# Performance work log

Hardware: AMD Instinct MI355X
Metric: run time of the kernel (lower is better)

## Reference

```python
"""Hybrid decoder block: forgetting attention (FoX) and differential attention run as parallel
branches on one sandwich-normalised input, merged by per-channel sigmoid gates, inside a
Conformer-style macaron pair of half-step SwiGLU FFNs. 16 learned meta tokens are prepended
before the first layer and dropped at the end.

Inputs:  x (BATCH, SEQ, D_MODEL) float32, meta_tokens (N_META, D_MODEL), per-layer weights
         stacked along a leading DEPTH axis.
Output:  (BATCH, SEQ, D_MODEL).
"""
import math, functools
import jax, jax.numpy as jnp
from jax import lax

D_MODEL = 4096
BATCH = 4
SEQ = 4096
DEPTH = 1

N_META = 16
Q_BLOCK = 128
FOX_HEADS = 16
FOX_HEAD_DIM = 128
DIFF_HEADS = 8
DIFF_HEAD_DIM = 128
D_FF = 11008
RMS_EPS = 1e-6
ALIBI_MAX_BIAS = 8.0

FOX_WIDTH = FOX_HEADS * FOX_HEAD_DIM
DIFF_QK_WIDTH = DIFF_HEADS * 2 * DIFF_HEAD_DIM
DIFF_V_WIDTH = DIFF_HEADS * 2 * DIFF_HEAD_DIM
IN_SPLITS = [FOX_WIDTH, 2 * FOX_WIDTH, 3 * FOX_WIDTH, 3 * FOX_WIDTH + FOX_HEADS,
             3 * FOX_WIDTH + FOX_HEADS + DIFF_QK_WIDTH,
             3 * FOX_WIDTH + FOX_HEADS + 2 * DIFF_QK_WIDTH,
             3 * FOX_WIDTH + FOX_HEADS + 2 * DIFF_QK_WIDTH + DIFF_V_WIDTH,
             3 * FOX_WIDTH + FOX_HEADS + 2 * DIFF_QK_WIDTH + DIFF_V_WIDTH + D_MODEL]
IN_COLS = IN_SPLITS[-1] + D_MODEL


def rms_norm(x, g):
    xf = x.astype(jnp.float32)
    y = xf * lax.rsqrt(jnp.mean(xf * xf, axis=-1, keepdims=True) + RMS_EPS)
    return (y * g.astype(jnp.float32)).astype(x.dtype)


def swiglu(x, w_gate, w_up, w_down):
    return (jax.nn.silu(x @ w_gate) * (x @ w_up)) @ w_down


def sweep_query_blocks(block_fn, q_args):
    """Apply block_fn(q_block_args, t_q) to the meta-token block (positions 0..N_META-1) and then
    to each Q_BLOCK-sized block of real positions; q_args are (B, L, ...) per-query arrays."""
    L = q_args[0].shape[1]
    n_blocks = (L - N_META) // Q_BLOCK
    meta_out = block_fn(tuple(a[:, :N_META] for a in q_args), jnp.arange(N_META, dtype=jnp.int32))

    def to_blocks(a):
        a = a[:, N_META:]
        a = a.reshape(a.shape[0], n_blocks, Q_BLOCK, *a.shape[2:])
        return jnp.moveaxis(a, 1, 0)

    t_real = N_META + jnp.arange(n_blocks * Q_BLOCK, dtype=jnp.int32).reshape(n_blocks, Q_BLOCK)
    real_out = lax.map(lambda xs: block_fn(xs[0], xs[1]),
                       (tuple(to_blocks(a) for a in q_args), t_real))
    real_out = jnp.moveaxis(real_out, 0, 1)
    real_out = real_out.reshape(real_out.shape[0], n_blocks * Q_BLOCK, *real_out.shape[3:])
    return jnp.concatenate([meta_out, real_out], axis=1)


def fox_block(q_args, t_q, k, v, c_k):
    """Forgetting attention for one query block.
    q (B,n,H,dh), c_q (B,n,H) cumulative log-forget at queries; k,v (B,L,H,dh); c_k (B,L,H)."""
    q, c_q = q_args
    k_pos = jnp.arange(k.shape[1], dtype=jnp.int32)
    s = jnp.einsum('bqhd,bkhd->bhqk', q, k, preferred_element_type=jnp.float32) * (FOX_HEAD_DIM ** -0.5)
    s = s + jnp.swapaxes(c_q, 1, 2)[..., None] - jnp.swapaxes(c_k, 1, 2)[:, :, None, :]
    causal = t_q[:, None] >= k_pos[None, :]
    s = jnp.where(causal, s, -jnp.inf)
    p = jax.nn.softmax(s, axis=-1).astype(v.dtype)
    return jnp.einsum('bhqk,bkhd->bqhd', p, v)


def diff_block(q_args, t_q, k, v, lam, slopes):
    """Differential attention with ALiBi for one query block.
    q (B,n,H,2,d); k (B,L,H,2,d); v (B,L,H,2d); lam scalar; slopes (H,)."""
    (q,) = q_args
    k_pos = jnp.arange(k.shape[1], dtype=jnp.int32)
    s = jnp.einsum('bqhcd,bkhcd->bhcqk', q, k, preferred_element_type=jnp.float32) * (DIFF_HEAD_DIM ** -0.5)
    dist = (t_q[:, None] - k_pos[None, :]).astype(jnp.float32)
    s = s - slopes[None, :, None, None, None] * dist[None, None, None]
    causal = t_q[:, None] >= k_pos[None, :]
    s = jnp.where(causal, s, -jnp.inf)
    p = jax.nn.softmax(s, axis=-1)
    a = p[:, :, 0] - lam * p[:, :, 1]
    return jnp.einsum('bhqk,bkhd->bqhd', a.astype(v.dtype), v)


def hybrid_mixer(u, w_in, b_forget, lambda_q1, lambda_k1, lambda_q2, lambda_k2, diff_subln_g,
                 w_o_fox, w_o_diff, w_out, lambda_init):
    B, L, _ = u.shape
    proj = u @ w_in
    fq, fk, fv, f_logit, dq, dk, dv, g_fox, g_diff = jnp.split(proj, IN_SPLITS, axis=-1)

    fq = fq.reshape(B, L, FOX_HEADS, FOX_HEAD_DIM)
    fk = fk.reshape(B, L, FOX_HEADS, FOX_HEAD_DIM)
    fv = fv.reshape(B, L, FOX_HEADS, FOX_HEAD_DIM)
    log_f = jax.nn.log_sigmoid(f_logit.astype(jnp.float32) + b_forget.astype(jnp.float32))
    c = jnp.cumsum(log_f, axis=1)
    fox_out = sweep_query_blocks(functools.partial(fox_block, k=fk, v=fv, c_k=c), (fq, c))

    dq = dq.reshape(B, L, DIFF_HEADS, 2, DIFF_HEAD_DIM)
    dk = dk.reshape(B, L, DIFF_HEADS, 2, DIFF_HEAD_DIM)
    dv = dv.reshape(B, L, DIFF_HEADS, 2 * DIFF_HEAD_DIM)
    f32 = jnp.float32
    lam = (jnp.exp(jnp.sum(lambda_q1.astype(f32) * lambda_k1.astype(f32)))
           - jnp.exp(jnp.sum(lambda_q2.astype(f32) * lambda_k2.astype(f32))) + lambda_init)
    slopes = jnp.exp2(-ALIBI_MAX_BIAS * jnp.arange(1, DIFF_HEADS + 1, dtype=f32) / DIFF_HEADS)
    diff_out = sweep_query_blocks(functools.partial(diff_block, k=dk, v=dv, lam=lam, slopes=slopes), (dq,))
    diff_out = rms_norm(diff_out, diff_subln_g) * (1.0 - lambda_init)

    y_fox = fox_out.reshape(B, L, FOX_WIDTH) @ w_o_fox
    y_diff = diff_out.reshape(B, L, DIFF_V_WIDTH) @ w_o_diff
    merged = jax.nn.sigmoid(g_fox) * y_fox + jax.nn.sigmoid(g_diff) * y_diff
    return merged @ w_out


def setup_inputs(seed: int = 0) -> dict:
    key = jax.random.key(seed)
    ks = jax.random.split(key, 24)
    f32 = jnp.float32

    def dense(k, shape):
        return jax.random.normal(k, shape, f32) * (shape[-2] ** -0.5)

    def gain(k, n):
        return 1.0 + 0.01 * jax.random.normal(k, (DEPTH, n), f32)

    return {
        "x": jax.random.normal(ks[0], (BATCH, SEQ, D_MODEL), f32),
        "meta_tokens": jax.random.normal(ks[1], (N_META, D_MODEL), f32),
        "ff1_pre_g": gain(ks[2], D_MODEL),
        "ff1_w_gate": dense(ks[3], (DEPTH, D_MODEL, D_FF)),
        "ff1_w_up": dense(ks[4], (DEPTH, D_MODEL, D_FF)),
        "ff1_w_down": dense(ks[5], (DEPTH, D_FF, D_MODEL)),
        "ff1_post_g": gain(ks[6], D_MODEL),
        "mix_pre_g": gain(ks[7], D_MODEL),
        "w_in": dense(ks[8], (DEPTH, D_MODEL, IN_COLS)),
        "b_forget": jax.random.uniform(ks[9], (DEPTH, FOX_HEADS), f32, 1.0, 3.0),
        "lambda_q1": 0.1 * jax.random.normal(ks[10], (DEPTH, DIFF_HEAD_DIM), f32),
        "lambda_k1": 0.1 * jax.random.normal(ks[11], (DEPTH, DIFF_HEAD_DIM), f32),
        "lambda_q2": 0.1 * jax.random.normal(ks[12], (DEPTH, DIFF_HEAD_DIM), f32),
        "lambda_k2": 0.1 * jax.random.normal(ks[13], (DEPTH, DIFF_HEAD_DIM), f32),
        "diff_subln_g": gain(ks[14], 2 * DIFF_HEAD_DIM),
        "w_o_fox": dense(ks[15], (DEPTH, FOX_WIDTH, D_MODEL)),
        "w_o_diff": dense(ks[16], (DEPTH, DIFF_V_WIDTH, D_MODEL)),
        "w_out": dense(ks[17], (DEPTH, D_MODEL, D_MODEL)),
        "mix_post_g": gain(ks[18], D_MODEL),
        "ff2_pre_g": gain(ks[19], D_MODEL),
        "ff2_w_gate": dense(ks[20], (DEPTH, D_MODEL, D_FF)),
        "ff2_w_up": dense(ks[21], (DEPTH, D_MODEL, D_FF)),
        "ff2_w_down": dense(ks[22], (DEPTH, D_FF, D_MODEL)),
        "ff2_post_g": gain(ks[23], D_MODEL),
    }


def reference(x, meta_tokens, ff1_pre_g, ff1_w_gate, ff1_w_up, ff1_w_down, ff1_post_g,
              mix_pre_g, w_in, b_forget, lambda_q1, lambda_k1, lambda_q2, lambda_k2, diff_subln_g,
              w_o_fox, w_o_diff, w_out, mix_post_g,
              ff2_pre_g, ff2_w_gate, ff2_w_up, ff2_w_down, ff2_post_g):
    B = x.shape[0]
    meta = jnp.broadcast_to(meta_tokens.astype(x.dtype)[None], (B, N_META, x.shape[-1]))
    h = jnp.concatenate([meta, x], axis=1)
    for layer in range(DEPTH):
        lambda_init = 0.8 - 0.6 * math.exp(-0.3 * layer)
        h = h + 0.5 * rms_norm(swiglu(rms_norm(h, ff1_pre_g[layer]), ff1_w_gate[layer],
                                      ff1_w_up[layer], ff1_w_down[layer]), ff1_post_g[layer])
        mix = hybrid_mixer(rms_norm(h, mix_pre_g[layer]), w_in[layer], b_forget[layer],
                           lambda_q1[layer], lambda_k1[layer], lambda_q2[layer], lambda_k2[layer],
                           diff_subln_g[layer], w_o_fox[layer], w_o_diff[layer], w_out[layer],
                           lambda_init)
        h = h + rms_norm(mix, mix_post_g[layer])
        h = h + 0.5 * rms_norm(swiglu(rms_norm(h, ff2_pre_g[layer]), ff2_w_gate[layer],
                                      ff2_w_up[layer], ff2_w_down[layer]), ff2_post_g[layer])
    return h[:, N_META:]
```

## Files before the change

### kernel.hip

```cpp
#include <hip/hip_runtime.h>
#include <cstdio>
#include <cstdint>
#ifndef EPI_NT
#define EPI_NT 1
#endif
#ifndef PG8_PRIO
#define PG8_PRIO 3
#endif
namespace pg8 {
#define PG8_LAS __attribute__((address_space(3)))
typedef unsigned short bf16_t;
typedef short bf16x8 __attribute__((ext_vector_type(8)));
typedef float f32x4 __attribute__((ext_vector_type(4)));
typedef unsigned u32x4 __attribute__((ext_vector_type(4)));
constexpr int BM = 256, BK = 64, HALF = 128, HTB = HALF * BK * 2  , STAGE_BYTES = 8 * HTB, NXCD = 8, WGM = 8;

__host__ __device__ __forceinline__ int lds_byte(int r, int c) { const int st = (r >> 4) * 2 + (c >> 5), rr = r & 15, cc = c & 31, ob = rr * 64 + cc * 2; return st * 1024 + (ob ^ (((ob >> 9) & 1) << 5)); }
__host__ __device__ __forceinline__ void stage_rc(int b, int& R, int& C) { const int st = b / 1024, sb = b % 1024, swz = sb ^ (((sb >> 9) & 1) << 5); R = (st >> 1) * 16 + swz / 64; C = (st & 1) * 32 + (swz % 64) / 2; }
__host__ __device__ __forceinline__ int perm32(int rho) { const int n = rho >> 4, i = rho & 15; return 8 * (i >> 2) + 4 * n + (i & 3); }

struct Unit { int pm, pn; };
struct Gemm { const bf16_t* A; const bf16_t* Bt; int M, N, K, lda, ldb; int pshA = 30, pshB = 30; size_t pstrA = 0, pstrB = 0; };

struct StaticOrder {
// ... 130 lines not shown
struct EpiGateOut {
    static constexpr bool PERM = true, AFTER_DRAIN = false, ROWSCALE = false;
    bf16_t* O; const bf16_t* G;
    __device__ __forceinline__ void operator()(const f32x4 (&acc)[2][2][4][2], const Unit& u, int wr, int wc, int fr, int fq, const PG8_LAS float*) const {
        const int row0 = u.pm * BM + wr * 64 + fr; const int col0 = u.pn * BM + wc * 32 + 8 * fq;
#pragma unroll
        for (int ai = 0; ai < 2; ++ai)
#pragma unroll
            for (int m = 0; m < 4; ++m) { const size_t row = (size_t)(row0 + ai * HALF + m * 16);
#pragma unroll
                for (int bj = 0; bj < 2; ++bj) { const int col = col0 + bj * HALF;
                    const u32x4 gw = *(const u32x4*)(G + row * 8192 + 4096 + col);
                    f32x4 v0 = acc[ai][bj][m][0], v1 = acc[ai][bj][m][1];
                    v0[0] *= sigm(bf_lo(gw.x)); v0[1] *= sigm(bf_hi(gw.x)); v0[2] *= sigm(bf_lo(gw.y)); v0[3] *= sigm(bf_hi(gw.y));
                    v1[0] *= sigm(bf_lo(gw.z)); v1[1] *= sigm(bf_hi(gw.z)); v1[2] *= sigm(bf_lo(gw.w)); v1[3] *= sigm(bf_hi(gw.w));
                    u32x4 w; w.x = cvt_pk_bf16(v0[0], v0[1]); w.y = cvt_pk_bf16(v0[2], v0[3]); w.z = cvt_pk_bf16(v1[0], v1[1]); w.w = cvt_pk_bf16(v1[2], v1[3]);
                    *(u32x4*)(O + row * 4096 + col) = w; } }
    }
};

typedef int i32x4 __attribute__((ext_vector_type(4)));
typedef int i32x8 __attribute__((ext_vector_type(8)));
__device__ __forceinline__ i32x8 cat8(bf16x8 a, bf16x8 b) { const i32x4 x = __builtin_bit_cast(i32x4, a), y = __builtin_bit_cast(i32x4, b); return __builtin_shufflevector(x, y, 0, 1, 2, 3, 4, 5, 6, 7); }
template <class Epi, class Sched, bool ALIGN_EPI, class Mid = MidNone, bool F8 = false>
__device__ __forceinline__ void gemm_phase(PG8_LAS unsigned char* lds, const int tid, const Gemm g, const Sched& S, const Epi& E, const Mid MH = Mid{}) {
    const int wid = __builtin_amdgcn_readfirstlane(tid >> 6), lane = tid & 63, wr = wid >> 2, wc = wid & 3, fr = lane & 15, fq = lane >> 4;
    const int K = g.K, nt = K / BK;
    unsigned voffA[2], voffB[2];
#pragma unroll
    for (int i = 0; i < 2; ++i) { int R, C; stage_rc(tid * 16 + i * 8192, R, C); const int Rb = Epi::PERM ? ((R & ~31) + perm32(R & 31)) : R;
        voffA[i] = (unsigned)(R * g.lda + C) * 2u; voffB[i] = (unsigned)(Rb * g.ldb + C) * 2u; }
    const size_t kstep = (size_t)(BK * 2);
    const size_t hstepA = (size_t)HALF * g.lda * 2, hstepB = (size_t)HALF * g.ldb * 2;
    const size_t tstepA = 2 * hstepA, tstepB = 2 * hstepB;
    const unsigned ldsw = (unsigned)wid * 1024u;
    const int aoff = lds_byte(wr * 64 + fr, fq * 8), boff = lds_byte(wc * 32 + fr, fq * 8);
#define PG8_SA(b, h) (((b) * 2 + (h)) * HTB)
#define PG8_SB(b, h) ((4 + (b) * 2 + (h)) * HTB)
#define PG8_STAGE(bufoff, gbase, voff) do { _Pragma("unroll") for (int _i = 0; _i < 2; ++_i) \
        __builtin_amdgcn_global_load_lds((const unsigned*)((const char*)(gbase) + (voff)[_i]), (PG8_LAS unsigned*)(lds + (bufoff) + ldsw + _i * 8192), 16, 0, 0); } while (0)
#define PG8_LDA(dst, b, h) do { _Pragma("unroll") for (int m = 0; m < 4; ++m) _Pragma("unroll") for (int k = 0; k < 2; ++k) dst[m][k] = *(const PG8_LAS bf16x8*)(lds + PG8_SA(b, h) + aoff + m * 2048 + k * 1024); } while (0)
#define PG8_LDB(dst, b, h) do { _Pragma("unroll") for (int n = 0; n < 2; ++n) _Pragma("unroll") for (int k = 0; k < 2; ++k) dst[n][k] = *(const PG8_LAS bf16x8*)(lds + PG8_SB(b, h) + boff + n * 2048 + k * 1024); } while (0)
#define PG8_MMA(ai, bj, At, Bt) do { if (PG8_PRIO) __builtin_amdgcn_s_setprio(PG8_PRIO); _Pragma("unroll") for (int m = 0; m < 4; ++m) _Pragma("unroll") for (int n = 0; n < 2; ++n) { \
        if constexpr (F8) { asm volatile("v_mfma_scale_f32_16x16x128_f8f6f4 %0, %1, %2, %0, %3, %3 op_sel_hi:[0,0,0]" : "+v"(acc[ai][bj][m][n]) : "v"(cat8(Bt[n][0], Bt[n][1])), "v"(cat8(At[m][0], At[m][1])), "v"(f8one)); }   \
        else { _Pragma("unroll") for (int k = 0; k < 2; ++k) acc[ai][bj][m][n] = __builtin_amdgcn_mfma_f32_16x16x32_bf16(Bt[n][k], At[m][k], acc[ai][bj][m][n], 0, 0, 0); } } \
        if (PG8_PRIO) __builtin_amdgcn_s_setprio(0); } while (0)
#define PG8_WAIT_V(n) asm volatile("s_waitcnt vmcnt(" #n ")" ::: "memory")
#define PG8_WAIT_L(n) asm volatile("s_waitcnt lgkmcnt(" #n ")" ::: "memory")
#define PG8_BAR __builtin_amdgcn_s_barrier()
#define PG8_SCHED __builtin_amdgcn_sched_barrier(0)
    Unit cur, nxt; int ui = 0;
    if (!S.next(0, cur)) return;
    constexpr int RSL_OFF = STAGE_BYTES; int rpar = 0;
#define PG8_RSPF(uu, par) do { if constexpr (Epi::ROWSCALE) { if (wid == 0) __builtin_amdgcn_global_load_lds((const unsigned*)(E.rs + (size_t)(uu).pm * BM + lane * 4), (PG8_LAS unsigned*)(lds + RSL_OFF + (par) * 1024), 16, 0, 0); } } while (0)
    PG8_RSPF(cur, 0);
    f32x4 acc[2][2][4][2];
#pragma unroll
    for (int a = 0; a < 2; ++a)
#pragma unroll
        for (int b = 0; b < 2; ++b)
#pragma unroll
            for (int m = 0; m < 4; ++m)
#pragma unroll
                for (int n = 0; n < 2; ++n) acc[a][b][m][n] = (f32x4){0.f, 0.f, 0.f, 0.f};
    bf16x8 At[4][2], B0[2][2], B1[2][2];
    int f8one = 0x7F7F7F7F; if constexpr (F8) asm volatile("" : "+v"(f8one));
    const char* cA = (const char*)g.A + (size_t)cur.pm * tstepA; const char* cB = (const char*)g.Bt + (size_t)cur.pn * tstepB;
    S.a_ready(cur);
    PG8_STAGE(PG8_SB(0, 0), cB, voffB); PG8_STAGE(PG8_SB(0, 1), cB + hstepB, voffB); PG8_STAGE(PG8_SA(0, 0), cA, voffA); PG8_STAGE(PG8_SA(0, 1), cA + hstepA, voffA);
    if (wr == 1) PG8_BAR;
    PG8_WAIT_V(2); PG8_BAR;
    PG8_STAGE(PG8_SB(1, 0), cB + kstep, voffB); PG8_STAGE(PG8_SA(1, 0), cA + kstep, voffA); PG8_STAGE(PG8_SB(1, 1), cB + hstepB + kstep, voffB);
    PG8_WAIT_V(6); PG8_BAR;
    for (;;) {
        const bool has_next = S.next(ui + 1, nxt);
        const char* nA = has_next ? (const char*)g.A + (size_t)nxt.pm * tstepA : cA; const char* nB = has_next ? (const char*)g.Bt + (size_t)nxt.pn * tstepB : cB;
        for (int t = 0; t < nt; t += 2) {
            const bool last = (t == nt - 2);
            const char* a1 = cA + (size_t)(t >> g.pshA) * g.pstrA + (size_t)((t & ((1 << g.pshA) - 1)) + 1) * kstep;
            const int t2 = t + 2;
            const char* a2 = last ? nA : cA + (size_t)(t2 >> g.pshA) * g.pstrA + (size_t)(t2 & ((1 << g.pshA) - 1)) * kstep;
            const char* b2 = last ? nB : cB + (size_t)(t2 >> g.pshB) * g.pstrB + (size_t)(t2 & ((1 << g.pshB) - 1)) * kstep;
            const char* a3 = a2 + kstep; const char* b3 = b2 + kstep;
            if (last && has_next) { S.a_ready(nxt); PG8_RSPF(nxt, rpar ^ 1); }
            if constexpr (Mid::ON) { if (t == MH.tmid) MH(acc, cur, wr, wc, fr, fq); }
            PG8_LDB(B0, 0, 0); PG8_LDB(B1, 0, 1); PG8_SCHED; PG8_LDA(At, 0, 0); PG8_STAGE(PG8_SA(1, 1), a1 + hstepA, voffA);
            PG8_WAIT_V(8); PG8_WAIT_L(0); PG8_BAR; PG8_MMA(0, 0, At, B0); PG8_MMA(0, 1, At, B1); PG8_BAR; PG8_SCHED;
            PG8_LDA(At, 0, 1); PG8_STAGE(PG8_SB(0, 0), b2, voffB); PG8_STAGE(PG8_SB(0, 1), b2 + hstepB, voffB); PG8_STAGE(PG8_SA(0, 0), a2, voffA);
            PG8_WAIT_V(8); PG8_WAIT_L(0); PG8_BAR; PG8_MMA(1, 0, At, B0); PG8_MMA(1, 1, At, B1); PG8_BAR; PG8_SCHED;
            PG8_LDB(B0, 1, 0); PG8_LDB(B1, 1, 1); PG8_SCHED; PG8_LDA(At, 1, 0); PG8_STAGE(PG8_SA(0, 1), a2 + hstepA, voffA);
            PG8_WAIT_V(8); PG8_WAIT_L(0); PG8_BAR; PG8_MMA(0, 0, At, B0); PG8_MMA(0, 1, At, B1); PG8_BAR; PG8_SCHED;
            PG8_LDA(At, 1, 1); PG8_STAGE(PG8_SB(1, 0), b3, voffB); PG8_STAGE(PG8_SB(1, 1), b3 + hstepB, voffB); PG8_STAGE(PG8_SA(1, 0), a3, voffA);
            PG8_WAIT_V(8); PG8_WAIT_L(0); PG8_BAR; PG8_MMA(1, 0, At, B0); PG8_MMA(1, 1, At, B1); PG8_BAR; PG8_SCHED;
        }
        if constexpr (ALIGN_EPI) { if (wr == 0) PG8_BAR; }
        if constexpr (F8) {
            asm volatile("s_nop 15\n\ts_nop 15" : "+v"(acc[0][0][0][0]), "+v"(acc[0][0][0][1]), "+v"(acc[0][0][1][0]), "+v"(acc[0][0][1][1]), "+v"(acc[0][0][2][0]), "+v"(acc[0][0][2][1]), "+v"(acc[0][0][3][0]), "+v"(acc[0][0][3][1]),
                                                   "+v"(acc[0][1][0][0]), "+v"(acc[0][1][0][1]), "+v"(acc[0][1][1][0]), "+v"(acc[0][1][1][1]), "+v"(acc[0][1][2][0]), "+v"(acc[0][1][2][1]), "+v"(acc[0][1][3][0]), "+v"(acc[0][1][3][1]) :: "memory");
            asm volatile("" : "+v"(acc[1][0][0][0]), "+v"(acc[1][0][0][1]), "+v"(acc[1][0][1][0]), "+v"(acc[1][0][1][1]), "+v"(acc[1][0][2][0]), "+v"(acc[1][0][2][1]), "+v"(acc[1][0][3][0]), "+v"(acc[1][0][3][1]),
                              "+v"(acc[1][1][0][0]), "+v"(acc[1][1][0][1]), "+v"(acc[1][1][1][0]), "+v"(acc[1][1][1][1]), "+v"(acc[1][1][2][0]), "+v"(acc[1][1][2][1]), "+v"(acc[1][1][3][0]), "+v"(acc[1][1][3][1]) :: "memory"); }
        E(acc, cur, wr, wc, fr, fq, (const PG8_LAS float*)(lds + RSL_OFF + rpar * 1024)); S.done(cur); rpar ^= 1;
        if (!has_next) break;
#pragma unroll
        for (int a = 0; a < 2; ++a)
#pragma unroll
            for (int b = 0; b < 2; ++b)
#pragma unroll
                for (int m = 0; m < 4; ++m)
#pragma unroll
                    for (int n = 0; n < 2; ++n) acc[a][b][m][n] = (f32x4){0.f, 0.f, 0.f, 0.f};
        cur = nxt; cA = nA; cB = nB; ++ui;
        if constexpr (ALIGN_EPI) { if (wr == 1) PG8_BAR; }
    }
    PG8_WAIT_V(0);
    if constexpr (!ALIGN_EPI) { if (wr == 0) PG8_BAR; }
    PG8_BAR;
#undef PG8_SA
#undef PG8_SB
#undef PG8_STAGE
#undef PG8_LDA
#undef PG8_LDB
#undef PG8_MMA
#undef PG8_WAIT_V
#undef PG8_WAIT_L
#undef PG8_BAR
#undef PG8_SCHED
#undef PG8_RSPF
}
}
#ifndef ATT_PRIO
#define ATT_PRIO 2
#endif
#ifndef ATT_STAGGER
#define ATT_STAGGER 0
#endif
namespace att {
typedef unsigned short bf16_t;
typedef short bf16x8 __attribute__((ext_vector_type(8)));
typedef short s16x4 __attribute__((ext_vector_type(4)));
typedef float f32x16 __attribute__((ext_vector_type(16)));
typedef float f32x4 __attribute__((ext_vector_type(4)));
typedef unsigned u32x4 __attribute__((ext_vector_type(4)));
constexpr int D = 128, NW = 8, QBLK = 32, KVBLK = 64, QB = NW * QBLK;
constexpr int SHM_V = KVBLK * D * 2, SHM_K = KVBLK * D * 2;
constexpr int OFF_WS = 2 * SHM_V + 2 * SHM_K;
constexpr int OFF_BIAS = OFF_WS + NW * 64 * 4;
constexpr int OFF_Q = OFF_BIAS + 2 * 64 * 4;
constexpr int OFF_OST = 69632;
constexpr int OST_PITCH = 136, OST_WAVE = 32 * OST_PITCH * 2;
constexpr int LDS_BYTES = OFF_OST + NW * OST_WAVE;
static_assert(OFF_Q + 16 <= OFF_OST, "attention LDS map");
constexpr int PKV = 12288;
constexpr int PO = 6144;
constexpr int META_ROW0 = 16384;
constexpr float SCALE = 0.08838834764831845f;
constexpr float C2 = 1.4426950408889634f * SCALE;
constexpr float THR = 8.f;
constexpr unsigned WBIG = 0x40000000u;

#define KSWZ(row, colB) ((row) * 256 + ((colB) ^ (((row) & 7) << 4)))
#define SBAR() __builtin_amdgcn_sched_barrier(0)
__device__ __forceinline__ int v_st(int k, int c) { const int kk = (k & ~0xC) | ((k & 4) << 1) | ((k & 8) >> 1); return ((kk >> 3) * 4 + (c >> 5)) * 512 + ((kk & 7) * 32 + (c & 31)) * 2; }
__device__ __forceinline__ int v_rd_base(int lane) { return ((lane & 3) << 3) | (((lane >> 2) & 3) << 6) | (((lane >> 4) & 1) << 5) | (((lane >> 5) & 1) << 8); }
constexpr int v_rd_off(int d0, int ks, int half) { return d0 * 512 + ks * 4096 + half * 2048; }
__device__ __forceinline__ int crow(int r, int hi) { return (r & 3) + 8 * (r >> 2) + 4 * hi; }
__device__ __forceinline__ unsigned cvtpk(float lo, float hi) { unsigned r; asm volatile("v_cvt_pk_bf16_f32 %0, %1, %2" : "=v"(r) : "v"(lo), "v"(hi)); return r; }
__device__ __forceinline__ bf16x8 load8(const bf16_t* p) { return *reinterpret_cast<const bf16x8*>(p); }

__device__ __forceinline__ void mask_tile(f32x16& p0, f32x16& p1, int dq) {
    const float NEG = -__builtin_inff();
#pragma unroll
    for (int r = 0; r < 16; ++r) {
        const int c = (r & 3) + 8 * (r >> 2);
        if ((unsigned)(dq - c) >= WBIG) p0[r] = NEG;
        if ((unsigned)(dq - c - 32) >= WBIG) p1[r] = NEG;
    }
}
__device__ __forceinline__ void mask_tile0(f32x16& p0, f32x16& p1) {
    const float NEG = -__builtin_inff();
#pragma unroll
    for (int r = 0; r < 16; ++r) { p0[r] = NEG; if (r < 8) p1[r] = NEG; }
}
__device__ __forceinline__ void partialSM(f32x16& p0, f32x16& p1, float& m_reg, float& mn, float& alpha) {
    float pmax = p0[0]; for (int r = 1; r < 16; ++r) pmax = fmaxf(pmax, p0[r]); for (int r = 0; r < 16; ++r) pmax = fmaxf(pmax, p1[r]);
    { auto rr = __builtin_amdgcn_permlane32_swap(__float_as_uint(pmax), __float_as_uint(pmax), false, false);
      pmax = fmaxf(__uint_as_float(rr[0]), __uint_as_float(rr[1])); }
    if (__builtin_expect(__all((pmax - m_reg) * SCALE <= THR), 1)) { mn = m_reg; alpha = 1.f; }
    else { mn = fmaxf(m_reg, pmax); alpha = __builtin_amdgcn_exp2f((m_reg - mn) * C2); m_reg = mn; }
    const float mnL = -mn * C2;
    for (int r = 0; r < 16; ++r) p0[r] = fmaf(p0[r], C2, mnL); for (int r = 0; r < 16; ++r) p1[r] = fmaf(p1[r], C2, mnL);
    for (int r = 0; r < 16; ++r) p0[r] = __builtin_amdgcn_exp2f(p0[r]);
}
__device__ __forceinline__ void finishSM(f32x16& p0, f32x16& p1, float alpha, float& l_reg, bf16x8& pa0, bf16x8& pa1, bf16x8& pa2, bf16x8& pa3) {
    for (int r = 0; r < 16; ++r) p1[r] = __builtin_amdgcn_exp2f(p1[r]);
// ... 458 lines not shown
}
__device__ __forceinline__ void row_store_bf16_fp8(bf16* orow, unsigned char* o8row, int lane, const f32x4 (&v)[16]) {
    GAS v2u* o = (GAS v2u*)orow + lane; GAS unsigned* o8 = (GAS unsigned*)o8row + lane;
#pragma unroll
    for (int j = 0; j < 16; ++j) { v2u w; w.x = pk2(v[j].x, v[j].y); w.y = pk2(v[j].z, v[j].w); o[64 * j] = w;
        o8[64 * j] = pg8::pack_fp8x4(v[j].x * pg8::F8_USCALE, v[j].y * pg8::F8_USCALE, v[j].z * pg8::F8_USCALE, v[j].w * pg8::F8_USCALE); }
}
__device__ __forceinline__ void row_norm_store_bf16(bf16* orow, int lane, const f32x4 (&v)[16], float rstd, const LAS f32x4* g) {
    GAS v2u* o = (GAS v2u*)orow + lane;
#pragma unroll
    for (int j = 0; j < 16; ++j) { const f32x4 gg = g[lane + 64 * j]; v2u w; w.x = pk2(v[j].x * rstd * gg.x, v[j].y * rstd * gg.y); w.y = pk2(v[j].z * rstd * gg.z, v[j].w * rstd * gg.w); o[64 * j] = w; }
}

typedef short s_bf16x8 __attribute__((ext_vector_type(8)));
template <int NX, class Task>
__device__ __forceinline__ void skinny16(Frame& F, int K, int ntasks, const Task& T) {
    const int wid = F.wave, lane = F.lane, fr = lane & 15, fq = lane >> 4;
    LAS f32x4* part = (LAS f32x4*)(F.lds + RING_OFF);
    const int spw = K / 256;
    for (int task = blockIdx.x; task < ntasks; task += F.G) {
        const bf16* xp[NX]; const bf16* yp; int ldx, ldy; T.ptrs(task, xp, yp, ldx, ldy);
        f32x4 acc[NX];
#pragma unroll
        for (int n = 0; n < NX; ++n) acc[n] = (f32x4){0.f, 0.f, 0.f, 0.f};
        const unsigned koff = (unsigned)(wid * spw * 32 + 8 * fq);
        const unsigned ylane = (unsigned)(fr * ldy), xlane = (unsigned)(fr * ldx);
        for (int s = 0; s < spw; s += 8) {
            s_bf16x8 yv[8], xv[NX][8];
#pragma unroll
            for (int i = 0; i < 8; ++i) if (s + i < spw) { const unsigned k = koff + 32u * (unsigned)(s + i);
                yv[i] = *(const GAS s_bf16x8*)((const GAS char*)yp + (size_t)((ylane + T.ykoff(k)) * 2u));
#pragma unroll
                for (int n = 0; n < NX; ++n) xv[n][i] = *(const GAS s_bf16x8*)((const GAS char*)xp[n] + (size_t)((xlane + T.xkoff(k)) * 2u)); }
#pragma unroll
            for (int i = 0; i < 8; ++i) if (s + i < spw) {
#pragma unroll
                for (int n = 0; n < NX; ++n) acc[n] = __builtin_amdgcn_mfma_f32_16x16x32_bf16(xv[n][i], yv[i], acc[n], 0, 0, 0); }
        }
#pragma unroll
        for (int n = 0; n < NX; ++n) part[(wid * NX + n) * 64 + lane] = acc[n];
        LDS_WAIT(); __syncthreads();
        if (wid == 0) { f32x4 v[NX];
#pragma unroll
            for (int n = 0; n < NX; ++n) { v[n] = part[n * 64 + lane];
#pragma unroll
                for (int w = 1; w < NWAVES; ++w) v[n] = v[n] + part[(w * NX + n) * 64 + lane]; }
            T.store(task, fr, fq, v); }
        LDS_WAIT(); __syncthreads();
    }
}
__device__ __forceinline__ float sigm_f(float x) { return __builtin_amdgcn_rcpf(1.0f + __builtin_amdgcn_exp2f(-LOG2E * x)); }
constexpr size_t HID_PSTR = (size_t)MT * 4096;
struct SkGateUp {
    const bf16* WGU; const bf16* U; bf16* HID; const float* rs;
    __device__ __forceinline__ unsigned ykoff(unsigned k) const { return k; }
    __device__ __forceinline__ unsigned xkoff(unsigned k) const { return k; }
    __device__ __forceinline__ void ptrs(int t, const bf16* (&xp)[2], const bf16*& yp, int& ldx, int& ldy) const { xp[0] = WGU + (size_t)(256 * (t >> 3) + 16 * (t & 7)) * DM; xp[1] = xp[0] + (size_t)128 * DM; yp = U + (size_t)MR * PU; ldx = DM; ldy = PU; }
    __device__ __forceinline__ void store(int t, int fr, int fq, const f32x4 (&vv)[2]) const {
        const float r = rs[MR + fr]; const f32x4 v[2] = {vv[0] * r, vv[1] * r};
        v2u w; w.x = pk2(v[0][0] * sigm_f(v[0][0]) * v[1][0], v[0][1] * sigm_f(v[0][1]) * v[1][1]); w.y = pk2(v[0][2] * sigm_f(v[0][2]) * v[1][2], v[0][3] * sigm_f(v[0][3]) * v[1][3]);
        const int c = 16 * t + 4 * fq; *(GAS v2u*)(HID + (size_t)(c >> 12) * HID_PSTR + (size_t)(MR + fr) * 4096 + (c & 4095)) = w; }
};
struct SkDown {
    const bf16* WD; const bf16* HID; bf16* Y;
    __device__ __forceinline__ unsigned ykoff(unsigned k) const { return (k >> 12) * (unsigned)HID_PSTR + (k & 4095u); }
    __device__ __forceinline__ unsigned xkoff(unsigned k) const { return (k >> 12) * (unsigned)WD_PSTR + (k & 4095u); }
    __device__ __forceinline__ void ptrs(int t, const bf16* (&xp)[1], const bf16*& yp, int& ldx, int& ldy) const { xp[0] = WD + (size_t)(16 * t) * 4096; yp = HID + (size_t)MR * 4096; ldx = 4096; ldy = 4096; }
    __device__ __forceinline__ void store(int t, int fr, int fq, const f32x4 (&v)[1]) const {
        v2u w; w.x = pk2(v[0][0], v[0][1]); w.y = pk2(v[0][2], v[0][3]); *(GAS v2u*)(Y + (size_t)(MR + fr) * DM + 16 * t + 4 * fq) = w; }
};
struct SkWin {
    const bf16* WIN; const bf16* U; bf16* QKV; float* FLOG; const float* rs;
    __device__ __forceinline__ unsigned ykoff(unsigned k) const { return k; }
    __device__ __forceinline__ unsigned xkoff(unsigned k) const { return k; }
    __device__ __forceinline__ void ptrs(int t, const bf16* (&xp)[1], const bf16*& yp, int& ldx, int& ldy) const { ldx = DM; ldy = PU;
        if (t < 1025) { xp[0] = WIN + (size_t)20480 * DM; yp = U + (size_t)(16 * t) * PU; } else { xp[0] = WIN + (size_t)(4096 + 16 * (t - 1025)) * DM; yp = U + (size_t)MR * PU; } }
    __device__ __forceinline__ void store(int t, int fr, int fq, const f32x4 (&vv)[1]) const {
        const f32x4 v[1] = {vv[0] * rs[t < 1025 ? 16 * t + fr : MR + fr]};
        if (t < 1025) { *(GAS f32x4*)(FLOG + (size_t)(16 * t + fr) * 16 + 4 * fq) = v[0]; }
        else { v2u w; w.x = pk2(v[0][0], v[0][1]); w.y = pk2(v[0][2], v[0][3]); *(GAS v2u*)(QKV + (size_t)(MR + fr) * PQKV + 4096 + 16 * (t - 1025) + 4 * fq) = w; } }
};
constexpr int G0_OFF = 0, G1_OFF = 16384;

__device__ __forceinline__ void phase_norm0(Frame& F, KP kp) {
    const float* x = karg<const float>(kp, A_X); const float* meta = karg<const float>(kp, A_META); bf16* U = wsp<bf16>(kp, WS_U); float* RS = wsp<float>(kp, WS_RS0);
    const int gw = F.vcu * NWAVES + F.wave, NGW = F.G * NWAVES;
    for (int m = gw; m < MR + NMETA; m += NGW) {
        f32x4 v[16]; row_load_f32(m < MR ? x + (size_t)m * DM : meta + (size_t)(m - MR) * DM, F.lane, v);
        const float rstd = row_rstd(v);
        row_store_bf16(U + (size_t)m * PU, F.lane, v);
        if (F.lane == 0) RS[m] = rstd;
    }
    __syncthreads();
}
template <int STEP>
__device__ __forceinline__ void phase_post(Frame& F, KP kp) {
    float* out = karg<float>(kp, A_OUT); bf16* U = wsp<bf16>(kp, WS_U); const bf16* Y = wsp<bf16>(kp, WS_Y); unsigned char* U8 = wsp<unsigned char>(kp, WS_U8);
    float* RS = wsp<float>(kp, STEP == 1 ? WS_RS1 : WS_RS2);
    gain_to_lds(F, karg<const float>(kp, STEP == 1 ? A_G_FF1_POST : STEP == 2 ? A_G_MIX_POST : A_G_FF2_POST), G0_OFF); LDS_WAIT(); __syncthreads();
    const LAS f32x4* g0 = (const LAS f32x4*)(F.lds + G0_OFF);
    const int gw = F.vcu * NWAVES + F.wave, NGW = F.G * NWAVES;
    for (int m = gw; m < (STEP == 1 ? MR + NMETA : MR); m += NGW) {
        asm volatile("" ::: "memory");
        v2u y[16]; f32x4 h[16];
        row_load_bf16p(Y + (size_t)m * DM, F.lane, y);
        { v2u hp[16]; row_load_bf16p(U + (size_t)m * PU, F.lane, hp);
#pragma unroll
          for (int j = 0; j < 16; ++j) h[j] = unpack4(hp[j]); }
        const float ry = (STEP == 2 ? 1.0f : 0.5f) * row_rstd_p(y);
#pragma unroll
        for (int j = 0; j < 16; ++j) { const f32x4 gg = g0[F.lane + 64 * j]; h[j] = h[j] + unpack4(y[j]) * ry * gg; }
        if (STEP == 3) row_store_f32(out + (size_t)m * DM, F.lane, h);
        else { const float rh = row_rstd(h);
            asm volatile("s_waitcnt vmcnt(0)" ::: "memory");
            if (m < MR) row_store_bf16_fp8(U + (size_t)m * PU, U8 + (size_t)m * DM, F.lane, h); else row_store_bf16(U + (size_t)m * PU, F.lane, h);
            if (F.lane == 0) RS[m] = rh; }
    }
    __syncthreads();
}
__device__ __forceinline__ void phase_scan(Frame& F, KP kp) {
    const float* b_forget = karg<const float>(kp, A_B_FORGET); const float* FLOG = wsp<float>(kp, WS_FLOG); float* KB = wsp<float>(kp, WS_KB); int* JLO = wsp<int>(kp, WS_JLO);
    const int gw = F.vcu * NWAVES + F.wave, NGW = F.G * NWAVES;
    for (int task = gw; task < NB * 16; task += NGW) {
        const int b = task >> 4, h = task & 15; const float bf = b_forget[h];
        float v[65];
        const int dbase = 65 * F.lane - 64, sel = MR + 16 - b * SEQ;
#pragma unroll
        for (int k = 0; k < 65; ++k) { const int d = dbase + k; const int row = d + b * SEQ + ((d >> 31) & sel);
            v[k] = FLOG[(size_t)(unsigned)row * 16 + h]; }
        float run = 0.f;
#pragma unroll
        for (int k = 0; k < 65; ++k) { const int e = 65 * F.lane + k; const float z = v[k] + bf;
            const float ez = __builtin_amdgcn_exp2f(-LOG2E * fabsf(z));
            const float ls = fminf(z, 0.f) - 0.6931471805599453f * __builtin_amdgcn_logf(1.0f + ez);
            const unsigned keep = ~(unsigned)((e - 48) >> 31);
            run += __uint_as_float(__float_as_uint(ls) & keep); v[k] = run; }
        float incl = run;
#pragma unroll
        for (int d = 1; d < 64; d <<= 1) { const float o = __shfl_up(incl, d); if (F.lane >= d) incl += o; }
        const float off = incl - run;
        float* kb = KB + (size_t)task * EKV + 65 * F.lane;
#pragma unroll
        for (int k = 0; k < 65; ++k) kb[k] = -ISCALE * (off + v[k]);
        asm volatile("s_waitcnt vmcnt(0)" ::: "memory");
        const float* kbrow = KB + (size_t)task * EKV;
        const float tend = __hip_atomic_load(kbrow + 64 * F.lane + 63, __ATOMIC_RELAXED, __HIP_MEMORY_SCOPE_AGENT);
        int* jlo = JLO + task * 16;
        const float q0l = __hip_atomic_load(kbrow + 64 + 256 * (F.lane & 15), __ATOMIC_RELAXED, __HIP_MEMORY_SCOPE_AGENT);
#pragma unroll
        for (int qb = 0; qb < 16; ++qb) {
            const float q0 = __builtin_amdgcn_readlane(q0l, qb);
            const unsigned long long keepm = __ballot(q0 - tend < SKIP_TH * ISCALE);
            int j = keepm ? __builtin_ctzll(keepm) : 0; j = (j > 4 * qb ? 4 * qb : j) & ~1;
            if (F.lane == 0) jlo[qb] = j;
        }
    }
}
template <bool PROBE_OUT> __device__ __forceinline__ void phase_diffnorm(Frame& F, KP kp) {
    const float* lq1 = karg<const float>(kp, A_LQ1); const float* lk1 = karg<const float>(kp, A_LK1); const float* lq2 = karg<const float>(kp, A_LQ2); const float* lk2 = karg<const float>(kp, A_LK2);
    const float* g_subln = karg<const float>(kp, A_G_SUBLN); bf16* AO = wsp<bf16>(kp, WS_AO);
    const int gw = F.vcu * NWAVES + F.wave, NGW = F.G * NWAVES;
    const float s1 = wave_sum(lq1[F.lane] * lk1[F.lane] + lq1[F.lane + 64] * lk1[F.lane + 64]);
    const float s2 = wave_sum(lq2[F.lane] * lk2[F.lane] + lq2[F.lane + 64] * lk2[F.lane + 64]);
    const float lam = expf(s1) - expf(s2) + LAMBDA_INIT;
    const int h = F.lane >> 3, sub = F.lane & 7;
    float gsub[32];
#pragma unroll
    for (int i = 0; i < 32; ++i) gsub[i] = g_subln[sub * 32 + i] * (1.0f - LAMBDA_INIT);
    for (int m = gw; m < MR; m += NGW) {
        const GAS v4u* p1 = (const GAS v4u*)(AO + (size_t)m * PAO + 2048 + h * 512 + sub * 32);
        const GAS v4u* p2 = (const GAS v4u*)(AO + (size_t)m * PAO + 2048 + h * 512 + 256 + sub * 32);
        float d[32]; float ss = 0.f;
#pragma unroll
        for (int q = 0; q < 4; ++q) { const v4u a = p1[q], b = p2[q];
            const unsigned aw[4] = {a.x, a.y, a.z, a.w}, bw[4] = {b.x, b.y, b.z, b.w};
#pragma unroll
            for (int i = 0; i < 4; ++i) { const float d0 = bflo(aw[i]) - lam * bflo(bw[i]), d1 = bfhi(aw[i]) - lam * bfhi(bw[i]); d[8 * q + 2 * i] = d0; d[8 * q + 2 * i + 1] = d1; ss += d0 * d0 + d1 * d1; } }
        ss += __shfl_xor(ss, 1); ss += __shfl_xor(ss, 2); ss += __shfl_xor(ss, 4);
        const float rstd = 1.0f / sqrtf(ss * (1.0f / 256.0f) + RMS_EPS);
        asm volatile("s_waitcnt vmcnt(0)" ::: "memory");
        GAS v4u* o = PROBE_OUT ? (GAS v4u*)(wsp<bf16>(kp, WS_MG) + (size_t)m * 4096 + h * 256 + sub * 32) : (GAS v4u*)(AO + (size_t)m * PAO + 2048 + h * 256 + sub * 32);
#pragma unroll
        for (int q = 0; q < 4; ++q) { v4u w;
            w.x = pk2(d[8 * q + 0] * rstd * gsub[8 * q + 0], d[8 * q + 1] * rstd * gsub[8 * q + 1]); w.y = pk2(d[8 * q + 2] * rstd * gsub[8 * q + 2], d[8 * q + 3] * rstd * gsub[8 * q + 3]);
            w.z = pk2(d[8 * q + 4] * rstd * gsub[8 * q + 4], d[8 * q + 5] * rstd * gsub[8 * q + 5]); w.w = pk2(d[8 * q + 6] * rstd * gsub[8 * q + 6], d[8 * q + 7] * rstd * gsub[8 * q + 7]);
            o[q] = w; }
    }
}
constexpr int est_nt(int vh, int qb) {
    const int ntabs = 4 * qb + 5;
    if (vh < 16) return ntabs < 17 ? ntabs : 17;
    const int h = (vh - 16) >> 2, W = 44 << (h + 1);
    int jlo = 64 + 256 * qb - W; jlo = jlo < 0 ? 0 : jlo / 64; jlo &= ~1;
    return ntabs - jlo;
}
struct ItemTab { unsigned short v[3072]; };
constexpr ItemTab make_items() {
    ItemTab t{}; int n = 0;
    for (int key = 65; key >= 1; --key)
// ... 163 lines not shown
```

Measured before the change: 10.12 ms.

## Software-pipeline row loads in norm/post phases and move RS prefetch after tile switch

The row-wise norm0 and post-residual phases now double-buffer: the next row's global loads are issued before the current row is normalised and stored, so memory latency overlaps with compute. The post phase also fuses the residual add, the bf16/fp8 stores and the sum of squares into one pass, dropping the extra vmcnt(0) wait and the separate rstd pass. The row-scale prefetch for the next GEMM tile moves from inside the last k-iteration to after the tile switch. These changes add register pressure from the second buffer set, and the prefetch now happens later.

```diff
diff --git a/kernel.hip b/kernel.hip
--- a/kernel.hip
+++ b/kernel.hip
@@ -236,7 +236,7 @@
             const char* a2 = last ? nA : cA + (size_t)(t2 >> g.pshA) * g.pstrA + (size_t)(t2 & ((1 << g.pshA) - 1)) * kstep;
             const char* b2 = last ? nB : cB + (size_t)(t2 >> g.pshB) * g.pstrB + (size_t)(t2 & ((1 << g.pshB) - 1)) * kstep;
             const char* a3 = a2 + kstep; const char* b3 = b2 + kstep;
-            if (last && has_next) { S.a_ready(nxt); PG8_RSPF(nxt, rpar ^ 1); }
+            if (last && has_next) S.a_ready(nxt);
             if constexpr (Mid::ON) { if (t == MH.tmid) MH(acc, cur, wr, wc, fr, fq); }
             PG8_LDB(B0, 0, 0); PG8_LDB(B1, 0, 1); PG8_SCHED; PG8_LDA(At, 0, 0); PG8_STAGE(PG8_SA(1, 1), a1 + hstepA, voffA);
             PG8_WAIT_V(8); PG8_WAIT_L(0); PG8_BAR; PG8_MMA(0, 0, At, B0); PG8_MMA(0, 1, At, B1); PG8_BAR; PG8_SCHED;
@@ -264,6 +264,7 @@
 #pragma unroll
                     for (int n = 0; n < 2; ++n) acc[a][b][m][n] = (f32x4){0.f, 0.f, 0.f, 0.f};
         cur = nxt; cA = nA; cB = nB; ++ui;
+        PG8_RSPF(cur, rpar);
         if constexpr (ALIGN_EPI) { if (wr == 1) PG8_BAR; }
     }
     PG8_WAIT_V(0);
@@ -888,16 +889,43 @@
 };
 constexpr int G0_OFF = 0, G1_OFF = 16384;
 
+__device__ __forceinline__ void norm0_row(bf16* U, float* RS, int m, int lane, const f32x4 (&v)[16]) {
+    const float rstd = row_rstd(v);
+    row_store_bf16(U + (size_t)m * PU, lane, v);
+    if (lane == 0) RS[m] = rstd;
+}
 __device__ __forceinline__ void phase_norm0(Frame& F, KP kp) {
     const float* x = karg<const float>(kp, A_X); const float* meta = karg<const float>(kp, A_META); bf16* U = wsp<bf16>(kp, WS_U); float* RS = wsp<float>(kp, WS_RS0);
     const int gw = F.vcu * NWAVES + F.wave, NGW = F.G * NWAVES;
-    for (int m = gw; m < MR + NMETA; m += NGW) {
-        f32x4 v[16]; row_load_f32(m < MR ? x + (size_t)m * DM : meta + (size_t)(m - MR) * DM, F.lane, v);
-        const float rstd = row_rstd(v);
-        row_store_bf16(U + (size_t)m * PU, F.lane, v);
-        if (F.lane == 0) RS[m] = rstd;
+    constexpr int M = MR + NMETA;
+    int m = gw;
+    f32x4 va[16], vb[16];
+    if (m < M) row_load_f32(m < MR ? x + (size_t)m * DM : meta + (size_t)(m - MR) * DM, F.lane, va);
+    while (m < M) {
+        const int m1 = m + NGW;
+        if (m1 < M) row_load_f32(m1 < MR ? x + (size_t)m1 * DM : meta + (size_t)(m1 - MR) * DM, F.lane, vb);
+        norm0_row(U, RS, m, F.lane, va);
+        if (m1 >= M) break;
+        const int m2 = m1 + NGW;
+        if (m2 < M) row_load_f32(m2 < MR ? x + (size_t)m2 * DM : meta + (size_t)(m2 - MR) * DM, F.lane, va);
+        norm0_row(U, RS, m1, F.lane, vb);
+        m = m2;
     }
     __syncthreads();
+}
+template <int STEP>
+__device__ __forceinline__ void post_row(float* out, bf16* U, unsigned char* U8, float* RS, const LAS f32x4* g0, int m, int lane, const v2u (&y)[16], const v2u (&hp)[16]) {
+    asm volatile("" ::: "memory");
+    const float ry = (STEP == 2 ? 1.0f : 0.5f) * row_rstd_p(y);
+    GAS f32x4* of = (GAS f32x4*)(out + (size_t)m * DM) + lane; GAS v2u* ob = (GAS v2u*)(U + (size_t)m * PU) + lane; GAS unsigned* o8 = (GAS unsigned*)(U8 + (size_t)m * DM) + lane;
+    float ss = 0.f;
+#pragma unroll
+    for (int j = 0; j < 16; ++j) { const f32x4 gg = g0[lane + 64 * j]; const f32x4 h = unpack4(hp[j]) + unpack4(y[j]) * ry * gg;
+        if (STEP == 3) of[64 * j] = h;
+        else { ss += (h.x * h.x + h.y * h.y) + (h.z * h.z + h.w * h.w);
+            v2u w; w.x = pk2(h.x, h.y); w.y = pk2(h.z, h.w); ob[64 * j] = w;
+            if (m < MR) o8[64 * j] = pg8::pack_fp8x4(h.x * pg8::F8_USCALE, h.y * pg8::F8_USCALE, h.z * pg8::F8_USCALE, h.w * pg8::F8_USCALE); } }
+    if (STEP != 3) { const float rh = 1.0f / sqrtf(wave_sum(ss) * (1.0f / DM) + RMS_EPS); if (lane == 0) RS[m] = rh; }
 }
 template <int STEP>
 __device__ __forceinline__ void phase_post(Frame& F, KP kp) {
@@ -906,21 +934,19 @@
     gain_to_lds(F, karg<const float>(kp, STEP == 1 ? A_G_FF1_POST : STEP == 2 ? A_G_MIX_POST : A_G_FF2_POST), G0_OFF); LDS_WAIT(); __syncthreads();
     const LAS f32x4* g0 = (const LAS f32x4*)(F.lds + G0_OFF);
     const int gw = F.vcu * NWAVES + F.wave, NGW = F.G * NWAVES;
-    for (int m = gw; m < (STEP == 1 ? MR + NMETA : MR); m += NGW) {
-        asm volatile("" ::: "memory");
-        v2u y[16]; f32x4 h[16];
-        row_load_bf16p(Y + (size_t)m * DM, F.lane, y);
-        { v2u hp[16]; row_load_bf16p(U + (size_t)m * PU, F.lane, hp);
-#pragma unroll
-          for (int j = 0; j < 16; ++j) h[j] = unpack4(hp[j]); }
-        const float ry = (STEP == 2 ? 1.0f : 0.5f) * row_rstd_p(y);
-#pragma unroll
-        for (int j = 0; j < 16; ++j) { const f32x4 gg = g0[F.lane + 64 * j]; h[j] = h[j] + unpack4(y[j]) * ry * gg; }
-        if (STEP == 3) row_store_f32(out + (size_t)m * DM, F.lane, h);
-        else { const float rh = row_rstd(h);
-            asm volatile("s_waitcnt vmcnt(0)" ::: "memory");
-            if (m < MR) row_store_bf16_fp8(U + (size_t)m * PU, U8 + (size_t)m * DM, F.lane, h); else row_store_bf16(U + (size_t)m * PU, F.lane, h);
-            if (F.lane == 0) RS[m] = rh; }
+    constexpr int M = (STEP == 1 ? MR + NMETA : MR);
+    int m = gw;
+    v2u ya[16], ha[16], yb[16], hb[16];
+    if (m < M) { row_load_bf16p(Y + (size_t)m * DM, F.lane, ya); row_load_bf16p(U + (size_t)m * PU, F.lane, ha); }
+    while (m < M) {
+        const int m1 = m + NGW;
+        if (m1 < M) { row_load_bf16p(Y + (size_t)m1 * DM, F.lane, yb); row_load_bf16p(U + (size_t)m1 * PU, F.lane, hb); }
+        post_row<STEP>(out, U, U8, RS, g0, m, F.lane, ya, ha);
+        if (m1 >= M) break;
+        const int m2 = m1 + NGW;
+        if (m2 < M) { row_load_bf16p(Y + (size_t)m2 * DM, F.lane, ya); row_load_bf16p(U + (size_t)m2 * PU, F.lane, ha); }
+        post_row<STEP>(out, U, U8, RS, g0, m1, F.lane, yb, hb);
+        m = m2;
     }
     __syncthreads();
 }
```

After: 10.09 ms. Within noise of the previous version (-0.3%).
